# Optimization experiments

Hardware: AMD Instinct MI355X
Metric: run time of the kernel (lower is better)

## Reference

```python
import jax, jax.numpy as jnp
from jax import lax
import numpy as np

D_MODEL = 2048
BATCH = 2
SEQ = 4096
DEPTH = 2
DEC_BATCH = 8
DEC_SEQ = 4
PAST_LEN = 16384
PAGE_SIZE = 128

POOL_WIDTH = D_MODEL // 2
POOL_WINDOWS = (2, 4, 8, 16)
POOL_GROUPS = len(POOL_WINDOWS)
POOL_GROUP_DIM = POOL_WIDTH // POOL_GROUPS
POOL_STATE = max(POOL_WINDOWS) - 1
N_HEADS = 16
HEAD_DIM = 64
N_KV_HEADS = 4
GQA = N_HEADS // N_KV_HEADS
ATT_WIDTH = N_HEADS * HEAD_DIM
KV_WIDTH = N_KV_HEADS * HEAD_DIM
N_KV_ROWS = 4
N_KV_PROJ = 6
BLOCK = 64
TOP_N = 16
WINDOW = 512
Q_BLOCK = 64
N_ATT_GATES = 3
SSM_WIDTH = D_MODEL // 2
SSM_GROUP_DIM = 16
SSM_GROUPS = SSM_WIDTH // SSM_GROUP_DIM
SSM_STATE = 64
DT_MIN = 0.001
DT_MAX = 0.1
N_BRANCH = 3
EPS = 1e-6
NEG = -1e30
FORCE = 1e4
IN_SPLITS = (POOL_WIDTH, POOL_WIDTH, ATT_WIDTH, N_KV_PROJ * KV_WIDTH, N_HEADS * N_ATT_GATES,
             ATT_WIDTH, SSM_WIDTH, SSM_WIDTH, N_BRANCH * D_MODEL)
D_IN = sum(IN_SPLITS)
IN_OFFSETS = tuple(int(v) for v in np.cumsum(IN_SPLITS)[:-1])


def _rmsnorm(x, g):
    x32 = x.astype(jnp.float32)
    y = x32 * lax.rsqrt(jnp.mean(x32 * x32, axis=-1, keepdims=True) + EPS)
    return (y * g.astype(jnp.float32)).astype(x.dtype)


def _pool_mixer(u, prefix, q0, w_pool, pool_scale):
    b, s, _ = u.shape
    ext = jnp.concatenate([prefix.astype(u.dtype), u], axis=1)
    e32 = ext.astype(jnp.float32)
    cs = jnp.cumsum(e32, axis=1)
    cs = jnp.concatenate([jnp.zeros_like(cs[:, :1]), cs], axis=1)
    pos = q0 + jnp.arange(s, dtype=jnp.int32)
    end = POOL_STATE + 1
    means = []
    for gi, w in enumerate(POOL_WINDOWS):
        lo, hi = gi * POOL_GROUP_DIM, (gi + 1) * POOL_GROUP_DIM
        tot = cs[:, end:end + s, lo:hi] - cs[:, end - w:end - w + s, lo:hi]
        cnt = jnp.minimum(pos + 1, w).astype(jnp.float32)
        means.append(tot / cnt[None, :, None])
    diff = jnp.concatenate(means, axis=-1) - e32[:, POOL_STATE:]
    diff = diff.reshape(b, s, POOL_GROUPS, POOL_GROUP_DIM)
    y = jnp.einsum('bsgc,gcd->bsgd', diff, w_pool.astype(jnp.float32)).reshape(b, s, POOL_WIDTH)
    y = y * pool_scale.astype(jnp.float32)
    return y.astype(u.dtype), ext[:, -POOL_STATE:]


def _block_gather(kb, ix):
    return kb[ix]


_gather_bk = jax.vmap(jax.vmap(_block_gather))


def _nsa_mixer(q, kv_new, gate_logits, kv_past, win_prefix, win_pos0, win_keep, pe_cmp, w_phi):
    b, s, _ = q.shape
    f32 = jnp.float32
    t0 = kv_past.shape[1]
    scale = HEAD_DIM ** -0.5
    q = q.reshape(b, s, N_KV_HEADS, GQA, HEAD_DIM)
    kvn = kv_new.reshape(b, s, N_KV_PROJ, N_KV_HEADS, HEAD_DIM)
    full = jnp.concatenate([kv_past.astype(kvn.dtype), kvn[:, :, :N_KV_ROWS]], axis=1)
    t = t0 + s
    nb = -(-t // BLOCK)
    full = jnp.pad(full, ((0, 0), (0, nb * BLOCK - t), (0, 0), (0, 0), (0, 0)))
    blk = full.reshape(b, nb, BLOCK, N_KV_ROWS, N_KV_HEADS, HEAD_DIM)
    kc = jnp.einsum('bnlkd,lde->bnke', blk[:, :, :, 0] + pe_cmp[0][:, None, :], w_phi[0])
    vc = jnp.einsum('bnlkd,lde->bnke', blk[:, :, :, 1] + pe_cmp[1][:, None, :], w_phi[1])
    pos = t0 + jnp.arange(s, dtype=jnp.int32)
    nidx = jnp.arange(nb, dtype=jnp.int32)
    sc = jnp.einsum('bskgd,bnkd->bkgsn', q, kc).astype(f32) * scale
    cvalid = nidx[None, :] < ((pos + 1) // BLOCK)[:, None]
    pc = jax.nn.softmax(jnp.where(cvalid, sc, NEG), axis=-1) * cvalid
    o_cmp = jnp.einsum('bkgsn,bnkd->bskgd', pc.astype(vc.dtype), vc)
    imp = pc.sum(axis=2)
    cur = (pos // BLOCK)[:, None]
    forced = (nidx[None] == 0) | (nidx[None] == cur) | (nidx[None] == cur - 1)
    score = jnp.where(forced, FORCE, jnp.where(nidx[None] < cur, imp, NEG))
    n_sel = min(TOP_N, nb)
    top_val, top_idx = lax.top_k(score, n_sel)
    sel_ok = top_val > NEG / 2
    ks_b = jnp.moveaxis(blk[:, :, :, 2], 3, 1)
    vs_b = jnp.moveaxis(blk[:, :, :, 3], 3, 1)
    kw_full = jnp.concatenate([win_prefix[:, :, 0].astype(kvn.dtype), kvn[:, :, 4]], axis=1)
    vw_full = jnp.concatenate([win_prefix[:, :, 1].astype(kvn.dtype), kvn[:, :, 5]], axis=1)
    lp = win_prefix.shape[1]
    qb = Q_BLOCK if s % Q_BLOCK == 0 else s
    nq = s // qb
    q_blocks = jnp.moveaxis(q.reshape(b, nq, qb, N_KV_HEADS, GQA, HEAD_DIM), 1, 0)
    idx_blocks = jnp.moveaxis(top_idx.reshape(b, N_KV_HEADS, nq, qb, n_sel), 2, 0)
    ok_blocks = jnp.moveaxis(sel_ok.reshape(b, N_KV_HEADS, nq, qb, n_sel), 2, 0)
    pos_blocks = pos.reshape(nq, qb)
    starts = jnp.arange(nq, dtype=jnp.int32) * qb
    coff = jnp.arange(BLOCK, dtype=jnp.int32)
    woff = jnp.arange(lp + qb, dtype=jnp.int32)

    def sparse_block(args):
        qx, ix, ok, pq, st = args
        kg = _gather_bk(ks_b, ix)
        vg = _gather_bk(vs_b, ix)
        ss = jnp.einsum('bqkgd,bkqjcd->bkgqjc', qx, kg).astype(f32) * scale
        kpos = ix[..., None] * BLOCK + coff
        m = ok[..., None] & (kpos <= pq[None, None, :, None, None])
        ss = jnp.where(m[:, :, None], ss, NEG)
        ps = jax.nn.softmax(ss.reshape(ss.shape[:4] + (-1,)), axis=-1).reshape(ss.shape)
        o_sel = jnp.einsum('bkgqjc,bkqjcd->bqkgd', ps.astype(vg.dtype), vg)
        kw = lax.dynamic_slice_in_dim(kw_full, st, lp + qb, axis=1)
        vw = lax.dynamic_slice_in_dim(vw_full, st, lp + qb, axis=1)
        kp = win_pos0 + st + woff
        sw = jnp.einsum('bqkgd,btkd->bkgqt', qx, kw).astype(f32) * scale
        mw = (kp[None] >= 0) & (kp[None] <= pq[:, None]) & (kp[None] > pq[:, None] - WINDOW)
        pw = jax.nn.softmax(jnp.where(mw, sw, NEG), axis=-1)
        o_win = jnp.einsum('bkgqt,btkd->bqkgd', pw.astype(vw.dtype), vw)
        return o_sel, o_win

    o_sel, o_win = lax.map(sparse_block, (q_blocks, idx_blocks, ok_blocks, pos_blocks, starts))
    o_sel = jnp.moveaxis(o_sel, 0, 1).reshape(b, s, N_KV_HEADS, GQA, HEAD_DIM)
    o_win = jnp.moveaxis(o_win, 0, 1).reshape(b, s, N_KV_HEADS, GQA, HEAD_DIM)
    g = jax.nn.sigmoid(gate_logits.astype(f32)).reshape(b, s, N_KV_HEADS, GQA, N_ATT_GATES)
    o = (g[..., 0:1] * o_cmp.astype(f32) + g[..., 1:2] * o_sel.astype(f32)
         + g[..., 2:3] * o_win.astype(f32))
    win_state = jnp.stack([kw_full[:, -win_keep:], vw_full[:, -win_keep:]], axis=2)
    return o.reshape(b, s, ATT_WIDTH).astype(kvn.dtype), kvn[:, :, :N_KV_ROWS], win_state


def _complex_affine_combine(e1, e2):
    a1r, a1i, b1r, b1i = e1
    a2r, a2i, b2r, b2i = e2
    return (a2r * a1r - a2i * a1i, a2r * a1i + a2i * a1r,
            a2r * b1r - a2i * b1i + b2r, a2r * b1i + a2i * b1r + b2i)


def _ssm_mixer(u, h0, lam_re, lam_im, log_step, b_re, b_im, c_re, c_im, d_skip, w_glu):
    b, s, _ = u.shape
    f32 = jnp.float32
    u32 = u.astype(f32).reshape(b, s, SSM_GROUPS, SSM_GROUP_DIM)
    lr, li = lam_re.astype(f32), lam_im.astype(f32)
    dt = jnp.exp(log_step.astype(f32))[:, None]
    mag = jnp.exp(lr * dt)
    ab_re, ab_im = mag * jnp.cos(li * dt), mag * jnp.sin(li * dt)
    den = lr * lr + li * li
    co_re = ((ab_re - 1.0) * lr + ab_im * li) / den
    co_im = (ab_im * lr - (ab_re - 1.0) * li) / den
    br, bi = b_re.astype(f32), b_im.astype(f32)
    bb_re = co_re[..., None] * br - co_im[..., None] * bi
    bb_im = co_re[..., None] * bi + co_im[..., None] * br
    bu_re = jnp.einsum('bsgc,gnc->bsgn', u32, bb_re)
    bu_im = jnp.einsum('bsgc,gnc->bsgn', u32, bb_im)
    h0r, h0i = h0[:, 0].astype(f32), h0[:, 1].astype(f32)
    bu_re = bu_re.at[:, 0].add(ab_re * h0r - ab_im * h0i)
    bu_im = bu_im.at[:, 0].add(ab_re * h0i + ab_im * h0r)
    a_re = jnp.broadcast_to(ab_re, bu_re.shape)
    a_im = jnp.broadcast_to(ab_im, bu_im.shape)
    _, _, hr, hi = lax.associative_scan(_complex_affine_combine, (a_re, a_im, bu_re, bu_im), axis=1)
    y = (jnp.einsum('gcn,bsgn->bsgc', c_re.astype(f32), hr)
         - jnp.einsum('gcn,bsgn->bsgc', c_im.astype(f32), hi))
    y = y.reshape(b, s, SSM_WIDTH) + d_skip.astype(f32) * u.astype(f32)
    z = jax.nn.gelu(y)
    out = z * jax.nn.sigmoid(z @ w_glu.astype(f32))
    new_state = jnp.stack([hr[:, -1], hi[:, -1]], axis=1)
    return out.astype(u.dtype), new_state.astype(h0.dtype)


def _layer(x, kv_past, win_prefix, win_pos0, win_keep, pool_prefix, ssm_h0, lw):
    (g_pre, g_post, w_in, w_pool, pool_scale, pe_cmp, w_phi, lam_re, lam_im, log_step,
     b_re, b_im, c_re, c_im, d_skip, w_glu, w_br_pool, w_br_nsa, w_br_ssm, w_out) = lw
    b, s, _ = x.shape
    q0 = kv_past.shape[1]
    h = _rmsnorm(x, g_pre)
    proj = h @ w_in
    pu, pz, q, kv, ag, az, su, sz, mg = jnp.split(proj, IN_OFFSETS, axis=-1)
    y_pool, pool_state = _pool_mixer(pu, pool_prefix, q0, w_pool, pool_scale)
    y_att, kv_rows, win_state = _nsa_mixer(q, kv, ag, kv_past, win_prefix, win_pos0, win_keep,
                                           pe_cmp, w_phi)
    y_ssm, ssm_state = _ssm_mixer(su, ssm_h0, lam_re, lam_im, log_step, b_re, b_im, c_re, c_im,
                                  d_skip, w_glu)
    br_pool = (y_pool * jax.nn.silu(pz)) @ w_br_pool
    br_att = (y_att * jax.nn.silu(az)) @ w_br_nsa
    br_ssm = (y_ssm * jax.nn.silu(sz)) @ w_br_ssm
    gm = jax.nn.sigmoid(mg.reshape(b, s, N_BRANCH, D_MODEL))
    merged = gm[:, :, 0] * br_pool + gm[:, :, 1] * br_att + gm[:, :, 2] * br_ssm
    out = merged @ w_out
    return x + _rmsnorm(out, g_post), kv_rows, win_state, pool_state, ssm_state


def setup_inputs(seed: int = 0) -> dict:
# ... rest of the reference not shown
```

## Files before the change

kernel.hip:

```cpp
#define MK_PER_PHASE 0
#include <hip/hip_runtime.h>
#include <cstdio>
#include <cstdint>

#ifndef MK_PER_PHASE
#define MK_PER_PHASE 0
#endif

#define LAS __attribute__((address_space(3)))
#define GAS __attribute__((address_space(1)))
typedef unsigned short bf16_t;
typedef short bf16x8 __attribute__((ext_vector_type(8)));
typedef float f32x4 __attribute__((ext_vector_type(4)));
typedef float f32x2 __attribute__((ext_vector_type(2)));
typedef float f32x16 __attribute__((ext_vector_type(16)));
typedef unsigned u32x4 __attribute__((ext_vector_type(4)));
typedef unsigned u32x2 __attribute__((ext_vector_type(2)));
typedef __bf16 bf16x2_t __attribute__((ext_vector_type(2)));

constexpr int DM = 2048, SEQ = 4096, PB = 2, SB = 8, SQ = 4, PAST = 16384;
constexpr int MPT = PB * SEQ;
constexpr int MROWS = MPT + SB * SQ;
constexpr int MPAD = 8448;
constexpr int DIN = 13872, NPROJ = 14080;
// ... 592 lines not shown
    }
}
template <int KP>
__device__ __forceinline__ void skinny_stage(LAS unsigned char* lds, const bf16_t* A, int lda, int tid) {
    constexpr int CH = KP / 8;
#pragma unroll 8
    for (int i = tid; i < 32 * CH; i += NT) { const int r = i / CH, c = i % CH; *(LAS u32x4*)(lds + r * (KP * 2 + 16) + c * 16) = *(const u32x4*)(A + (size_t)r * lda + 8 * c); }
    __syncthreads();
}
template <int KP>
__device__ __forceinline__ void skinny_tile(const LAS unsigned char* lds, const bf16_t* Bt, int ldb, int n0, int kbeg, int klen, int lane, f32x4& d0, f32x4& d1) {
    const int rw = lane & 15, q = lane >> 4;
    const bf16_t* wrow = Bt + (size_t)(n0 + rw) * ldb + 32 * q;
    const LAS unsigned char* a0 = lds + rw * (KP * 2 + 16) + (kbeg + 32 * q) * 2;
    const LAS unsigned char* a1 = a0 + 16 * (KP * 2 + 16);
    d0 = (f32x4){0.f, 0.f, 0.f, 0.f}; d1 = d0;
#pragma unroll 4
    for (int k0 = 0; k0 < klen; k0 += 128) {
        bf16x8 w[4];
#pragma unroll
        for (int s = 0; s < 4; ++s) w[s] = *(const bf16x8*)(wrow + k0 + 8 * s);
#pragma unroll
        for (int s = 0; s < 4; ++s) { const bf16x8 b0 = *(const LAS bf16x8*)(a0 + k0 * 2 + 16 * s), b1 = *(const LAS bf16x8*)(a1 + k0 * 2 + 16 * s);
            d0 = __builtin_amdgcn_mfma_f32_16x16x32_bf16(w[s], b0, d0, 0, 0, 0); d1 = __builtin_amdgcn_mfma_f32_16x16x32_bf16(w[s], b1, d1, 0, 0, 0); }
    }
}

__device__ __forceinline__ void skinny_proj(Frame& F, int l) {
    constexpr int NTASK = NPROJ / 128;
    bf16_t* P = (bf16_t*)(F.ws + WS_P); float* gate = (float*)(F.ws + WS_GATE);
    const bf16_t* W = (const bf16_t*)(F.ws + WS_WIN + l * al1m(SZ_WIN));
    bool staged = false;
    const int ntile = (MPT / 256) * (NPROJ / 256), nlight = (ntile % F.G) ? F.G - (ntile % F.G) : F.G, first = F.G - nlight;
    for (int it = 0; it < 2; ++it) { int task;
        if (F.bid >= first) task = (F.bid - first) + it * nlight; else { if (it) break; task = 2 * nlight + (first - 1 - F.bid); }
        if (task >= NTASK) break;
        if (!staged) { skinny_stage<DM>(F.lds, (const bf16_t*)(F.ws + WS_H) + (size_t)MPT * DM, DM, F.tid); staged = true; }
        const int n0 = task * 128 + F.wave * 16; f32x4 d[2];
        skinny_tile<DM>(F.lds, W, DM, n0, 0, DM, F.lane, d[0], d[1]);
        const int n = n0 + 4 * (F.lane >> 4), pn = n >> 8;
        int mode; if (pn < 4) mode = 0; else if (pn < 8) mode = 1; else if (pn < 12) mode = 5; else if (pn < 16) mode = 3; else if (pn < 18) mode = 0;
        else if (pn < 22) mode = 1; else if (pn < 26) mode = 0; else if (pn < 30) mode = 1; else if (pn < 54) mode = 2; else mode = 4;
#pragma unroll
        for (int tt = 0; tt < 2; ++tt) { const int t = 16 * tt + (F.lane & 15), row = MPT + t; f32x4 v = d[tt];
            if (mode == 4) { const int c = n - C_AG; if (c < 48) {
#pragma unroll
                for (int j = 0; j < 4; ++j) v[j] = sigmoidf_(v[j]);
                *(f32x4*)(gate + (size_t)row * 64 + c) = v; } }
            else {
                if (mode == 3) *(f32x4*)(F.out + O_KVS + ((size_t)l * 32 + t) * 1024 + n - C_CK) = v;
                if (mode == 5) v = v * SM_SCALE_L2E;
                if (mode == 1) {
#pragma unroll
                    for (int j = 0; j < 4; ++j) v[j] = siluf_(v[j]); }
                if (mode == 2) {
#pragma unroll
                    for (int j = 0; j < 4; ++j) v[j] = sigmoidf_(v[j]); }
                *(u32x2*)(P + (size_t)row * NPROJ + n) = pack4(v);
            } }
    }
    __syncthreads();
}
__device__ __forceinline__ void skinny_pool(Frame& F, int l) {
    const bf16_t* P = (const bf16_t*)(F.ws + WS_P); bf16_t* apool = (bf16_t*)(F.ws + WS_ABR);
    const bf16_t* W = (const bf16_t*)(F.ws + WS_WPOOL + l * al1m(SZ_WPOOL)); const float* pscale = FIN(IN_PSCALE) + l * 1024;
    bool staged = false;
    for (int task = F.G - 1 - F.bid; task < 8; task += F.G) {
        if (!staged) { skinny_stage<1024>(F.lds, (const bf16_t*)(F.ws + WS_DIFF) + (size_t)MPT * 1024, 1024, F.tid); staged = true; }
        const int z = task >> 1, n0 = (task & 1) * 128 + F.wave * 16; f32x4 d[2];
        skinny_tile<1024>(F.lds, W + (size_t)z * 65536, 256, n0, z * 256, 256, F.lane, d[0], d[1]);
        const int col = z * 256 + n0 + 4 * (F.lane >> 4);
        const f32x4 ps = *(const f32x4*)(pscale + col);
#pragma unroll
        for (int tt = 0; tt < 2; ++tt) { const int row = MPT + 16 * tt + (F.lane & 15);
            const f32x4 zf = unpack4(*(const u32x2*)(P + (size_t)row * NPROJ + C_PZ + col));
            *(u32x2*)(apool + (size_t)row * 1024 + col) = pack4(d[tt] * ps * zf); }
    }
    __syncthreads();
}
__device__ __forceinline__ void skinny_glu(Frame& F, int l) {
    const bf16_t* P = (const bf16_t*)(F.ws + WS_P); const bf16_t* Z = (const bf16_t*)(F.ws + WS_Z); bf16_t* assm = (bf16_t*)(F.ws + WS_ABR + 2 * SZ_ABR1);
    const bf16_t* W = (const bf16_t*)(F.ws + WS_WGLU + l * al1m(SZ_WGLU));
    bool staged = false;
    for (int task = F.G - 1 - F.bid; task < 8; task += F.G) {
        if (!staged) { skinny_stage<1024>(F.lds, Z + (size_t)MPT * 1024, 1024, F.tid); staged = true; }
        const int n0 = task * 128 + F.wave * 16; f32x4 d[2];
        skinny_tile<1024>(F.lds, W, 1024, n0, 0, 1024, F.lane, d[0], d[1]);
        const int col = n0 + 4 * (F.lane >> 4);
#pragma unroll
        for (int tt = 0; tt < 2; ++tt) { const int row = MPT + 16 * tt + (F.lane & 15);
            const f32x4 zf = unpack4(*(const u32x2*)(Z + (size_t)row * 1024 + col)), sf = unpack4(*(const u32x2*)(P + (size_t)row * NPROJ + C_SZ + col));
            f32x4 v = d[tt];
#pragma unroll
            for (int j = 0; j < 4; ++j) v[j] = zf[j] * sigmoidf_(v[j]) * sf[j];
            *(u32x2*)(assm + (size_t)row * 1024 + col) = pack4(v); }
    }
    __syncthreads();
}
__device__ __forceinline__ void skinny_branch(Frame& F, int l) {
    const bf16_t* P = (const bf16_t*)(F.ws + WS_P); float* brp = (float*)(F.ws + WS_BRP);
    const bf16_t* W = (const bf16_t*)(F.ws + WS_WBR + l * al1m(SZ_WBR));
    for (int task = F.G - 1 - F.bid; task < 48; task += F.G) {
        const int z = task >> 4, n0 = (task & 15) * 128 + F.wave * 16; f32x4 d[2];
        __syncthreads();
        skinny_stage<1024>(F.lds, (const bf16_t*)(F.ws + WS_ABR) + (size_t)z * MPAD * 1024 + (size_t)MPT * 1024, 1024, F.tid);
        skinny_tile<1024>(F.lds, W + (size_t)z * 2048 * 1024, 1024, n0, 0, 1024, F.lane, d[0], d[1]);
        const int col = n0 + 4 * (F.lane >> 4);
#pragma unroll
        for (int tt = 0; tt < 2; ++tt) { const int t = 16 * tt + (F.lane & 15), row = MPT + t;
            const f32x4 gm = unpack4(*(const u32x2*)(P + (size_t)row * NPROJ + C_MG + z * 2048 + col));
            *(f32x4*)(brp + ((size_t)z * 32 + t) * DM + col) = d[tt] * gm; }
    }
    __syncthreads();
}
__device__ __forceinline__ void skinny_out(Frame& F, int l) {
    const float* brp = (const float*)(F.ws + WS_BRP); bf16_t* outb = (bf16_t*)(F.ws + WS_OUTB);
    const bf16_t* W = (const bf16_t*)(F.ws + WS_WOUT + l * al1m(SZ_WOUT));
    bool staged = false;
    for (int task = F.G - 1 - F.bid; task < 64; task += F.G) {
        if (!staged) {
#pragma unroll 4
            for (int i = F.tid; i < 32 * (DM / 4); i += NT) { const int r = i / (DM / 4), c = i % (DM / 4);
                const f32x4 s = *(const f32x4*)(brp + (size_t)r * DM + 4 * c) + *(const f32x4*)(brp + (size_t)(32 + r) * DM + 4 * c) + *(const f32x4*)(brp + (size_t)(64 + r) * DM + 4 * c);
                *(LAS u32x2*)(F.lds + r * (DM * 2 + 16) + c * 8) = pack4(s); }
            __syncthreads(); staged = true; }
        const int tile = F.wave & 1, kq = F.wave >> 1, n0 = task * 32 + tile * 16; f32x4 d[2];
        skinny_tile<DM>(F.lds, W + kq * 512, DM, n0, kq * 512, 512, F.lane, d[0], d[1]);
        __syncthreads();
        LAS f32x4* red = (LAS f32x4*)F.lds;
        red[(F.wave * 2 + 0) * 64 + F.lane] = d[0]; red[(F.wave * 2 + 1) * 64 + F.lane] = d[1];
        staged = false;
        __syncthreads();
        if (kq == 0) {
#pragma unroll
            for (int tt = 0; tt < 2; ++tt) { f32x4 a = d[tt];
#pragma unroll
                for (int k2 = 1; k2 < 4; ++k2) a += red[((2 * k2 + tile) * 2 + tt) * 64 + F.lane];
                *(u32x2*)(outb + (size_t)(MPT + 16 * tt + (F.lane & 15)) * DM + n0 + 4 * (F.lane >> 4)) = pack4(a); } }
        __syncthreads();
    }
    __syncthreads();
}
__device__ __forceinline__ int keypos(int key) { return (key & ~12) | ((key & 4) << 1) | ((key & 8) >> 1); }

template <int W>
__device__ __forceinline__ void pool_diff_load(const bf16_t* P, const float* spool, int m, int c0, f32x4 (&v)[W]) {
    if (m < MPT) {
        const int s = m & (SEQ - 1);
#pragma unroll
        for (int j = 0; j < W; ++j) v[j] = (j <= s) ? unpack4(*(const u32x2*)(P + (size_t)(m - j) * NPROJ + C_PU + c0)) : (f32x4){0.f, 0.f, 0.f, 0.f};
    } else {
        const int b = (m - MPT) >> 2, i = (m - MPT) & 3;
#pragma unroll
        for (int j = 0; j < W; ++j) { const int idx = 15 + i - j;
            v[j] = (idx >= 15) ? unpack4(*(const u32x2*)(P + (size_t)(MPT + b * 4 + idx - 15) * NPROJ + C_PU + c0)) : *(const f32x4*)(spool + ((size_t)b * 15 + idx) * 1024 + c0); }
    }
}
template <int W>
__device__ __forceinline__ void pool_diff_store(bf16_t* D, int m, int c0, const f32x4 (&v)[W]) {
    int cnt = W; if (m < MPT) { const int s = m & (SEQ - 1); cnt = (s + 1 < W) ? s + 1 : W; }
    f32x4 sum = v[0];
#pragma unroll
    for (int j = 1; j < W; ++j) sum += v[j];
    *(u32x2*)(D + (size_t)m * 1024 + c0) = pack4(sum * (1.f / (float)cnt) - v[0]);
}
__device__ __forceinline__ void s2_pool_diff(Frame& F, int l) {
    const bf16_t* P = (const bf16_t*)(F.ws + WS_P); bf16_t* D = (bf16_t*)(F.ws + WS_DIFF);
    const float* spool = FIN(IN_SPOOL) + (size_t)l * SB * 15 * 1024;
    const int c0 = 4 * F.lane;
    for (int m = F.gw; m < MROWS; m += F.ngw) {
        f32x4 v2[2], v4[4], v8[8], v16[16];
        pool_diff_load<2>(P, spool, m, c0, v2); pool_diff_load<4>(P, spool, m, 256 + c0, v4); pool_diff_load<8>(P, spool, m, 512 + c0, v8); pool_diff_load<16>(P, spool, m, 768 + c0, v16);
        pool_diff_store<2>(D, m, c0, v2); pool_diff_store<4>(D, m, 256 + c0, v4); pool_diff_store<8>(D, m, 512 + c0, v8); pool_diff_store<16>(D, m, 768 + c0, v16);
    }
}

__device__ __forceinline__ void store8f(float* dst, const u32x4& x) { float f[8]; unpack8(x, f); *(f32x4*)dst = (f32x4){f[0], f[1], f[2], f[3]}; *(f32x4*)(dst + 4) = (f32x4){f[4], f[5], f[6], f[7]}; }

__device__ __forceinline__ void s2_state_outputs(Frame& F, int l) {
    const bf16_t* P = (const bf16_t*)(F.ws + WS_P);
    const int gt = F.gw * 64 + F.lane, ngt = F.ngw * 64;
    for (int it = gt; it < PB * 15 * 128; it += ngt) { const int c0 = (it & 127) * 8, r = (it >> 7) % 15, b = (it >> 7) / 15;
        store8f(F.out + O_POOLP + (((size_t)l * PB + b) * 15 + r) * 1024 + c0, *(const u32x4*)(P + (size_t)(b * SEQ + SEQ - 15 + r) * NPROJ + C_PU + c0)); }
    for (int it = gt; it < SB * 15 * 128; it += ngt) { const int c0 = (it & 127) * 8, r = (it >> 7) % 15, b = (it >> 7) / 15, e = 4 + r;
        float* dst = F.out + O_POOLS + (((size_t)l * SB + b) * 15 + r) * 1024 + c0;
        if (e < 15) { const float* sp = FIN(IN_SPOOL) + (((size_t)l * SB + b) * 15 + e) * 1024 + c0; *(f32x4*)dst = *(const f32x4*)sp; *(f32x4*)(dst + 4) = *(const f32x4*)(sp + 4); }
        else store8f(dst, *(const u32x4*)(P + (size_t)(MPT + b * 4 + e - 15) * NPROJ + C_PU + c0)); }
    for (int it = gt; it < PB * 512 * 64; it += ngt) { const int c0 = (it & 63) * 8, r = (it >> 6) & 511, b = it >> 15;
// ... 465 lines not shown
__device__ __forceinline__ void sample_pv(const float* base, const bf16_t* Pnew, int pcol, int count, const LAS int* koff, const LAS float* sc, LAS float* part, LAS float* oacc, int tid) {
    const int dq = tid & 15, ks = tid >> 4, per = (count + 31) >> 5, i0 = ks * per, i1 = (i0 + per < count) ? i0 + per : count;
    f32x4 a0 = {0.f, 0.f, 0.f, 0.f}, a1 = a0, a2 = a0, a3 = a0;
#pragma unroll 8
    for (int idx = i0; idx < i1; ++idx) { const int ko = koff[idx];
        f32x4 v = {0.f, 0.f, 0.f, 0.f};
        if (ko >= 0) v = *(const f32x4*)(base + (size_t)ko + 256 + 4 * dq);
        else if (ko != KOFF_INVALID) { const u32x2 x = *(const u32x2*)(Pnew + (size_t)(-1 - ko) * NPROJ + pcol + 256 + 4 * dq); v = (f32x4){bf2f(x.x & 0xffffu), __uint_as_float(x.x & 0xffff0000u), bf2f(x.y & 0xffffu), __uint_as_float(x.y & 0xffff0000u)}; }
        a0 += sc[idx] * v; a1 += sc[1040 + idx] * v; a2 += sc[2080 + idx] * v; a3 += sc[3120 + idx] * v; }
    *(LAS f32x4*)(part + ks * 256 + 4 * dq) = a0; *(LAS f32x4*)(part + ks * 256 + 64 + 4 * dq) = a1; *(LAS f32x4*)(part + ks * 256 + 128 + 4 * dq) = a2; *(LAS f32x4*)(part + ks * 256 + 192 + 4 * dq) = a3;
    __syncthreads();
    if (tid < 256) { float t = 0.f;
#pragma unroll 8
        for (int k = 0; k < 32; ++k) t += part[k * 256 + tid];
        oacc[tid] = t; }
    __syncthreads();
}

__device__ __forceinline__ void nsa_sample_unit(Frame& F, int l, int unit, int part_id) {
    const int tid = F.tid, qi = unit & 3, kvh = (unit >> 2) & 3, b = unit >> 4, row = MPT + b * 4 + qi;
    const bf16_t* P = (const bf16_t*)(F.ws + WS_P); const int* pt = (const int*)FIN(IN_PT);
    LAS float* qv = (LAS float*)(F.lds + SL_Q); LAS float* sc = (LAS float*)(F.lds + SL_SC); LAS float* imp = (LAS float*)(F.lds + SL_IMP); LAS float* red = (LAS float*)(F.lds + SL_RED);
    LAS int* list = (LAS int*)(F.lds + SL_LIST); LAS int* koff = (LAS int*)(F.lds + SL_KOFF); LAS float* part = (LAS float*)(F.lds + SL_PART); LAS float* oacc = (LAS float*)(F.lds + SL_OACC);
    __syncthreads();
    if (tid < 256) qv[tid] = bf2f(P[(size_t)row * NPROJ + C_Q + kvh * 256 + tid]) * (1.f / SM_SCALE_L2E);
    __syncthreads();
    float* soacc = (float*)(F.ws + WS_SOACC) + (size_t)unit * 768;
    if (part_id == 0) {
    {
        const int n = tid & 255, gp = tid >> 8;
        const bf16_t* kr = (const bf16_t*)(F.ws + WS_KCS) + ((size_t)(b * 4 + kvh) * 256 + n) * 64;
        float d0 = 0.f, d1 = 0.f;
#pragma unroll
        for (int j = 0; j < 8; ++j) { const u32x4 x = *(const u32x4*)(kr + 8 * j); float kf[8]; unpack8(x, kf);
#pragma unroll
            for (int e = 0; e < 8; ++e) { d0 += kf[e] * qv[(2 * gp) * 64 + 8 * j + e]; d1 += kf[e] * qv[(2 * gp + 1) * 64 + 8 * j + e]; } }
        sc[(2 * gp) * 1040 + n] = d0 * 0.125f; sc[(2 * gp + 1) * 1040 + n] = d1 * 0.125f;
    }
    __syncthreads();
    block_softmax4(sc, 256, red, tid);
    if (tid < 257) { float v; if (tid == 0 || tid >= 255) v = 1e4f; else v = sc[tid] + sc[1040 + tid] + sc[2080 + tid] + sc[3120 + tid]; imp[tid] = v; }
    {
        const int half = tid >> 8, gd = tid & 255, gh = gd >> 6, d = gd & 63;
        const bf16_t* vt = (const bf16_t*)(F.ws + WS_VCTS) + (size_t)(b * 4 + kvh) * 4 * 4096;
        float a = 0.f;
        for (int tl = 2 * half; tl < 2 * half + 2; ++tl) {
            const bf16_t* vr = vt + (size_t)tl * 4096 + d * 64;
#pragma unroll
            for (int j = 0; j < 8; ++j) { const u32x4 x = *(const u32x4*)(vr + 8 * j); float vf[8]; unpack8(x, vf);
#pragma unroll
                for (int e = 0; e < 8; ++e) a += sc[gh * 1040 + tl * 64 + keypos(8 * j + e)] * vf[e]; } }
        part[half * 256 + gd] = a;
    }
    __syncthreads();
    if (tid < 256) oacc[tid] = part[tid] + part[256 + tid];
    if (tid < 257) { const float si = imp[tid]; int rk = 0;
        for (int j = 0; j < 257; ++j) { const float sj = imp[j]; rk += (sj > si || (sj == si && j < tid)) ? 1 : 0; }
        if (rk < 16) list[rk] = tid; }
    __syncthreads();
    for (int idx = tid; idx < 1024; idx += NT) { const int blk = list[idx >> 6], kk = idx & 63; int ko;
        if (blk < 256) { const int page = pt[b * 128 + (blk >> 1)]; ko = (int)(((((size_t)l * NPOOL + page) * 128 + (blk & 1) * 64 + kk) * 4 + 2) * 256 + kvh * 64); }
        else ko = (kk <= qi) ? -1 - (MPT + b * 4 + kk) : KOFF_INVALID;
        koff[idx] = ko; }
    __syncthreads();
    sample_scores(FIN(IN_CACHE), P, C_SK + kvh * 64, 1024, koff, qv, sc, tid);
    __syncthreads();
    block_softmax4(sc, 1024, red, tid);
    sample_pv(FIN(IN_CACHE), P, C_SK + kvh * 64, 1024, koff, sc, part, oacc + 256, tid);
    soacc[tid] = oacc[tid];
    } else {
    for (int idx = tid; idx < 516; idx += NT) { int ko;
        if (idx < 512) ko = (idx > qi) ? (int)((((size_t)(l * SB + b) * 512 + idx) * 2) * 256 + kvh * 64) : KOFF_INVALID;
        else ko = (idx - 512 <= qi) ? -1 - (MPT + b * 4 + idx - 512) : KOFF_INVALID;
        koff[idx] = ko; }
    __syncthreads();
    sample_scores(FIN(IN_SWIN), P, C_WK + kvh * 64, 516, koff, qv, sc, tid);
    __syncthreads();
    block_softmax4(sc, 516, red, tid);
    sample_pv(FIN(IN_SWIN), P, C_WK + kvh * 64, 516, koff, sc, part, oacc + 512, tid);
    if (tid < 256) soacc[512 + tid] = oacc[512 + tid];
    }
    __syncthreads();
}
__device__ __forceinline__ void sample_combine(Frame& F) {
    const bf16_t* P = (const bf16_t*)(F.ws + WS_P); const float* so = (const float*)(F.ws + WS_SOACC);
    for (int it = F.gw * 64 + F.lane; it < 128 * 256; it += F.ngw * 64) {
        const int unit = it >> 8, t = it & 255, qi = unit & 3, kvh = (unit >> 2) & 3, b = unit >> 4, row = MPT + b * 4 + qi, head = kvh * 4 + (t >> 6), d = t & 63;
        const float* gt = (const float*)(F.ws + WS_GATE) + (size_t)row * 64 + head * 3;
        const float o = gt[0] * so[(size_t)unit * 768 + t] + gt[1] * so[(size_t)unit * 768 + 256 + t] + gt[2] * so[(size_t)unit * 768 + 512 + t];
        ((bf16_t*)(F.ws + WS_ABR + SZ_ABR1))[(size_t)row * 1024 + head * 64 + d] = (bf16_t)f2bf(o * bf2f(P[(size_t)row * NPROJ + C_AZ + head * 64 + d])); }
}

struct SsmPow { float r[4], i[4]; };
__device__ __forceinline__ void ssm_pows(float ar, float ai, SsmPow& p) {
    p.r[0] = ar; p.i[0] = ai;
    p.r[1] = ar * ar - ai * ai; p.i[1] = 2.f * ar * ai;
    p.r[2] = p.r[1] * ar - p.i[1] * ai; p.i[2] = p.r[1] * ai + p.i[1] * ar;
    p.r[3] = p.r[1] * p.r[1] - p.i[1] * p.i[1]; p.i[3] = 2.f * p.r[1] * p.i[1];
}
struct SsmUnit { SsmPow pw[2]; bf16x8 bfr[4]; float alr[2], ali[2]; };
__device__ __forceinline__ void ssm_unit_load(const Frame& F, int l, int g, int lane, SsmUnit& U) {
    const int n32 = lane & 31, h = lane >> 5;
    const float* sab = (const float*)(F.ws + WS_SAB + l * al1m(SZ_SAB)) + (size_t)g * 64 * 4;
    const bf16_t* bb16 = (const bf16_t*)(F.ws + WS_SBB16 + l * al1m(SZ_SBB16)) + (size_t)g * 2 * 64 * 16;
#pragma unroll
    for (int s = 0; s < 2; ++s) { const f32x4 ab = *(const f32x4*)(sab + (n32 + 32 * s) * 4); ssm_pows(ab.x, ab.y, U.pw[s]); U.alr[s] = ab.z; U.ali[s] = ab.w;
        U.bfr[2 * s] = *(const bf16x8*)(bb16 + (size_t)(n32 + 32 * s) * 16 + 8 * h); U.bfr[2 * s + 1] = *(const bf16x8*)(bb16 + (size_t)(64 + n32 + 32 * s) * 16 + 8 * h); }
}
template <bool FIX>
__device__ __forceinline__ void ssm_block32(const bf16x8& au, const SsmUnit& U, float (&Hr)[2], float (&Hi)[2], float (&H1r)[2], float (&H1i)[2], f32x16 (&Dr)[2], f32x16 (&Di)[2], int h) {
    f32x16 z;
#pragma unroll
    for (int i = 0; i < 16; ++i) z[i] = 0.f;
#pragma unroll
    for (int s = 0; s < 2; ++s) { Dr[s] = MFMA32(au, U.bfr[2 * s], z); Di[s] = MFMA32(au, U.bfr[2 * s + 1], z); }
#pragma unroll
    for (int s = 0; s < 2; ++s) {
        const float ar = U.pw[s].r[0], ai = U.pw[s].i[0], a4r = U.pw[s].r[3], a4i = U.pw[s].i[3];
#pragma unroll
        for (int j = 0; j < 4; ++j)
#pragma unroll
            for (int e = 1; e < 4; ++e) { const int i = 4 * j + e;
                const float nr = ar * Dr[s][i - 1] - ai * Di[s][i - 1] + Dr[s][i], ni = ar * Di[s][i - 1] + ai * Dr[s][i - 1] + Di[s][i]; Dr[s][i] = nr; Di[s][i] = ni; }
        float hr = Hr[s], hi = Hi[s];
#pragma unroll
        for (int j = 0; j < 4; ++j) {
            const float ownr = Dr[s][4 * j + 3], owni = Di[s][4 * j + 3], othr = __shfl_xor(ownr, 32), othi = __shfl_xor(owni, 32);
            const float evr = h ? othr : ownr, evi = h ? othi : owni, odr = h ? ownr : othr, odi = h ? owni : othi;
            const float inr0 = hr, ini0 = hi;
            float t = a4r * hr - a4i * hi + evr; hi = a4r * hi + a4i * hr + evi; hr = t;
            if (j == 0) { H1r[s] = hr; H1i[s] = hi; }
            const float inr1 = hr, ini1 = hi;
            t = a4r * hr - a4i * hi + odr; hi = a4r * hi + a4i * hr + odi; hr = t;
            if (FIX) { const float inr = h ? inr1 : inr0, ini = h ? ini1 : ini0;
#pragma unroll
                for (int e = 0; e < 4; ++e) { const int i = 4 * j + e; Dr[s][i] += U.pw[s].r[e] * inr - U.pw[s].i[e] * ini; Di[s][i] += U.pw[s].r[e] * ini + U.pw[s].i[e] * inr; } }
        }
        Hr[s] = hr; Hi[s] = hi;
    }
}
__device__ __forceinline__ bf16x8 ssm_load_au(const bf16_t* P, int m0, int ntok, int g, int lane) {
    const int t = lane & 31, h = lane >> 5;
    if (t < ntok) return *(const bf16x8*)(P + (size_t)(m0 + t) * NPROJ + C_SU + g * 16 + 8 * h);
    return (bf16x8){0, 0, 0, 0, 0, 0, 0, 0};
}
__device__ __forceinline__ void s2_ssm_pass1(Frame& F, int l) {
    const bf16_t* P = (const bf16_t*)(F.ws + WS_P); f32x2* E = (f32x2*)(F.ws + WS_SSME);
    const int lane = F.lane, n32 = lane & 31, h = lane >> 5;
    for (int u = F.gw; u < PB * 64 * SSM_NCH; u += F.ngw) {
        const int b = u >> 11, g = (u >> 5) & 63, ch = u & 31, m0 = b * SEQ + ch * SSM_L;
        SsmUnit U; ssm_unit_load(F, l, g, lane, U);
        float Hr[2] = {0.f, 0.f}, Hi[2] = {0.f, 0.f}, H1r[2], H1i[2];
        bf16x8 au = ssm_load_au(P, m0, 32, g, lane);
#pragma unroll 1
        for (int blk = 0; blk < SSM_L / 32; ++blk) {
            const bf16x8 an = ssm_load_au(P, m0 + 32 * ((blk + 1) & 3), 32, g, lane);
            f32x16 Dr[2], Di[2];
            ssm_block32<false>(au, U, Hr, Hi, H1r, H1i, Dr, Di, h);
            au = an;
        }
        if (h == 0) { f32x2* e = E + ((size_t)(b * 64 + g) * SSM_NCH + ch) * 64; e[n32] = (f32x2){Hr[0], Hi[0]}; e[32 + n32] = (f32x2){Hr[1], Hi[1]}; }
    }
}
__device__ __forceinline__ void s3_ssm_pass2(Frame& F, int l) {
    const bf16_t* P = (const bf16_t*)(F.ws + WS_P); const f32x2* E = (const f32x2*)(F.ws + WS_SSME); bf16_t* Z = (bf16_t*)(F.ws + WS_Z);
    LAS unsigned char* himg = F.lds + 65536 + F.wave * 8960;
    const int lane = F.lane, n32 = lane & 31, h = lane >> 5, tk = lane & 15, cq = lane >> 4;
    for (int u = F.gw; u < PB * 64 * SSM_NCH + SB * 64; u += F.ngw) {
        const bool smp = u >= PB * 64 * SSM_NCH;
        int b, g, ch, m0, nblk, ntok;
        if (!smp) { b = u >> 11; g = (u >> 5) & 63; ch = u & 31; m0 = b * SEQ + ch * SSM_L; nblk = SSM_L / 32; ntok = 32; }
        else { const int su = u - PB * 64 * SSM_NCH; b = su >> 6; g = su & 63; ch = 0; m0 = MPT + b * 4; nblk = 1; ntok = 4; }
        SsmUnit U; ssm_unit_load(F, l, g, lane, U);
        bf16x8 cmf[4];
// ... 45 lines not shown
        if (h == 0) {
            if (smp) { float* o = F.out + O_SSMS + ((size_t)(l * SB + b) * 2 * 64 + g) * 64 + n32;
#pragma unroll
                for (int s = 0; s < 2; ++s) { o[32 * s] = H1r[s]; o[64 * 64 + 32 * s] = H1i[s]; } }
            else if (ch == SSM_NCH - 1) { float* o = F.out + O_SSMP + ((size_t)(l * PB + b) * 2 * 64 + g) * 64 + n32;
#pragma unroll
                for (int s = 0; s < 2; ++s) { o[32 * s] = Hr[s]; o[64 * 64 + 32 * s] = Hi[s]; } }
        }
    }
}
struct Args { const float* in[27]; float* out; unsigned char* ws; int ph_lo, ph_hi; };
constexpr int N_PHASES = 15;

__global__ void __launch_bounds__(NT, 2) fwd_kernel(Args args) {
    extern __shared__ __attribute__((aligned(16))) unsigned char lds_raw[];
    Frame F;
    F.lds = (LAS unsigned char*)lds_raw;
    F.tid = threadIdx.x; F.lane = F.tid & 63; F.wave = __builtin_amdgcn_readfirstlane(F.tid >> 6);
    F.G = gridDim.x; F.bid = blockIdx.x; F.gw = F.bid * NWAVES + F.wave; F.ngw = F.G * NWAVES;
    F.out = args.out; F.ws = args.ws;
    volatile LAS unsigned* misc = (volatile LAS unsigned*)(F.lds + LDS_MISC);
    if (F.tid < 64) misc[F.tid] = 0u;
    __syncthreads();
    const int lo = args.ph_lo, hi = args.ph_hi;
#if MK_PER_PHASE
#define GRID_BAR() do { } while (0)
#else
    XcdBarrier bar = xcd_barrier_post((unsigned*)(F.ws + WS_CTL) + CW_BAR, misc + 8);
#define GRID_BAR() xcd_barrier(bar)
#endif
#ifdef ONLYPH
#define IN(k) ((((k)==0?0:(((k)-1)%7)+1))==ONLYPH && lo <= (k) && (k) < hi)
#else
#define IN(k) (lo <= (k) && (k) < hi)
#endif
#define BOTH(k) (IN(k) && IN((k) + 1))
#ifndef PROBE_PH
#define PROBE_PH -1
#endif
#define REPS(k) _Pragma("unroll 1") for (int rep_ = 0; rep_ < ((PROBE_PH) == (k) ? 2 : 1); ++rep_)
#define PHASE_BEGIN() do { int t_ = threadIdx.x; asm volatile("" : "+v"(t_)); F.tid = t_; F.lane = t_ & 63; F.wave = __builtin_amdgcn_readfirstlane(t_ >> 6); \
    F.gw = F.bid * NWAVES + F.wave; GAS unsigned char* w_ = (GAS unsigned char*)args.ws; asm volatile("" : "+s"(w_)); F.ws = (unsigned char*)w_; \
    GAS float* o_ = (GAS float*)args.out; asm volatile("" : "+s"(o_)); F.out = (float*)o_; } while (0)
    if (IN(0)) { PHASE_BEGIN(); REPS(0) phase_prologue(F); if (BOTH(0)) GRID_BAR(); }
    for (int l = 0; l < 2; ++l) {
        const int p0 = 1 + 7 * l;
        if (IN(p0)) {
            PHASE_BEGIN();
            pg8::Gemm g{(const bf16_t*)(F.ws + WS_H), (const bf16_t*)(F.ws + WS_WIN + l * al1m(SZ_WIN)), DM, DM, DM, 0, 0};
            pg8::TileOrder S; S.init(MPT / 256, NPROJ / 256, 1, 0, F.G, F.bid);
            EpiProj E{(bf16_t*)(F.ws + WS_P), (float*)(F.ws + WS_GATE), F.out, l};
            REPS(1) pg8::gemm_phase(F.lds, g, S, E);
            skinny_proj(F, l);
            if (BOTH(p0)) GRID_BAR();
        }
        if (IN(p0 + 1)) {
            PHASE_BEGIN();
            REPS(2) {
#ifndef SK_A
            REPS(21) s2_compress(F, l);
#endif
            __syncthreads();
#ifndef SK_B
            PHASE_BEGIN();
            REPS(22) s2_ssm_pass1(F, l);
#endif
#ifndef SK_C
            PHASE_BEGIN();
            REPS(23) s2_pool_diff(F, l);
#endif
#ifndef SK_D
            PHASE_BEGIN();
            REPS(24) s2_state_outputs(F, l);
#endif
#ifndef SK_E
            PHASE_BEGIN();
            REPS(25) s2_vt_images(F);
#endif
            }
            if (BOTH(p0 + 1)) GRID_BAR();
        }
        if (IN(p0 + 2)) {
            PHASE_BEGIN();
            REPS(3) {
#ifndef SK_F
            REPS(31) for (int p = F.bid; p < 256; p += F.G) { const int bk = p >> 5, j = p & 31;
#pragma unroll 1
                for (int k2 = 0; k2 < 2; ++k2) nsa_prompt_unit(F, l, bk >> 2, bk & 3, k2 ? j : 63 - j); }
#endif
#ifndef SK_G
            PHASE_BEGIN();
            REPS(32) for (int u = F.bid; u < 256; u += F.G) nsa_sample_unit(F, l, u >> 1, u & 1);
#endif
            __syncthreads();
#ifndef SK_H
            PHASE_BEGIN();
            REPS(33) s3_ssm_pass2(F, l);
#endif
            __syncthreads();
            }
            if (BOTH(p0 + 2)) GRID_BAR();
        }
        if (IN(p0 + 3)) {
            PHASE_BEGIN();
            sample_combine(F);
            REPS(4) {
            const int hg = F.G >> 1;
            if (F.bid < hg) {
                pg8::Gemm g{(const bf16_t*)(F.ws + WS_Z), (const bf16_t*)(F.ws + WS_WGLU + l * al1m(SZ_WGLU)), 1024, 1024, 1024, 0, 0};
                pg8::TileOrder S; S.init(MPT / 256, 4, 1, 0, hg, F.bid);
                EpiGlu E{(bf16_t*)(F.ws + WS_ABR + 2 * SZ_ABR1), (const bf16_t*)(F.ws + WS_P), (const bf16_t*)(F.ws + WS_Z)};
                pg8::gemm_phase(F.lds, g, S, E);
            } else {
                pg8::Gemm g{(const bf16_t*)(F.ws + WS_DIFF), (const bf16_t*)(F.ws + WS_WPOOL + l * al1m(SZ_WPOOL)), 1024, 256, 256, 256, 65536};
                pg8::TileOrder S; S.init(MPT / 256, 1, 4, 0, F.G - hg, F.bid - hg);
                EpiPool E{(bf16_t*)(F.ws + WS_ABR), (const bf16_t*)(F.ws + WS_P), FIN(IN_PSCALE) + l * 1024};
                pg8::gemm_phase(F.lds, g, S, E);
            }
            skinny_glu(F, l); skinny_pool(F, l);
            }
            if (BOTH(p0 + 3)) GRID_BAR();
        }
        if (IN(p0 + 4)) {
            PHASE_BEGIN();
            pg8::Gemm g{(const bf16_t*)(F.ws + WS_ABR), (const bf16_t*)(F.ws + WS_WBR + l * al1m(SZ_WBR)), 1024, 1024, 1024, (size_t)MPAD * 1024, (size_t)2048 * 1024};
            pg8::TileOrder S; S.init(MPT / 256, 8, 3, 1, F.G, F.bid);
            EpiBranch E{(bf16_t*)(F.ws + WS_MERGED), (const bf16_t*)(F.ws + WS_P)};
            REPS(5) { pg8::gemm_phase(F.lds, g, S, E); skinny_branch(F, l); }
            if (BOTH(p0 + 4)) GRID_BAR();
        }
        if (IN(p0 + 5)) {
            PHASE_BEGIN();
            pg8::Gemm g{(const bf16_t*)(F.ws + WS_MERGED), (const bf16_t*)(F.ws + WS_WOUT + l * al1m(SZ_WOUT)), DM, DM, DM, 0, 0};
            pg8::TileOrder S; S.init(MPT / 256, 8, 1, 0, F.G, F.bid);
            EpiOut E{(bf16_t*)(F.ws + WS_OUTB)};
            REPS(6) { pg8::gemm_phase(F.lds, g, S, E); skinny_out(F, l); }
            if (BOTH(p0 + 5)) GRID_BAR();
        }
        if (IN(p0 + 6)) {
            PHASE_BEGIN();
            REPS(7) phase_norm(F, l);
            if (BOTH(p0 + 6)) GRID_BAR();
        }
    }
#undef IN
#undef BOTH
}

extern "C" void kernel_launch(void* const* d_in, const int* in_sizes, int n_in, void* d_out, int out_size, void* d_ws, size_t ws_size, hipStream_t stream) {
    static int grid = 0;
    if (grid == 0) {
        if (n_in != 27 || out_size != (int)O_TOTAL || ws_size < WS_END) { fprintf(stderr, "kernel_launch: unexpected problem shape (n_in %d, out %d, ws %zu < %zu)\n", n_in, out_size, ws_size, (size_t)WS_END); grid = -1; return; }
        int dev = 0, cus = 0, per_cu = 0;
        if (hipGetDevice(&dev) != hipSuccess || hipDeviceGetAttribute(&cus, hipDeviceAttributeMultiprocessorCount, dev) != hipSuccess) { grid = -1; return; }
        if (hipFuncSetAttribute((const void*)fwd_kernel, hipFuncAttributeMaxDynamicSharedMemorySize, LDS_BYTES) != hipSuccess) { fprintf(stderr, "kernel_launch: hipFuncSetAttribute failed\n"); grid = -1; return; }
        if (hipOccupancyMaxActiveBlocksPerMultiprocessor(&per_cu, (const void*)fwd_kernel, NT, LDS_BYTES) != hipSuccess || per_cu < 1)
            fprintf(stderr, "kernel_launch: note: occupancy query reports %d workgroups per CU\n", per_cu);
        (void)hipGetLastError();
        grid = cus;
    }
    if (grid < 0) return;
    if (hipMemsetAsync((char*)d_ws + WS_CTL, 0, CTL_ZERO_BYTES, stream) != hipSuccess) return;
    Args a{};
    for (int i = 0; i < 27; ++i) a.in[i] = (const float*)d_in[i];
    a.out = (float*)d_out; a.ws = (unsigned char*)d_ws;
#if MK_PER_PHASE
    for (int k = 0; k < N_PHASES; ++k) { a.ph_lo = k; a.ph_hi = k + 1; hipLaunchKernelGGL(fwd_kernel, dim3(grid), dim3(NT), LDS_BYTES, stream, a); }
#else
    a.ph_lo = 0; a.ph_hi = N_PHASES;
    hipLaunchKernelGGL(fwd_kernel, dim3(grid), dim3(NT), LDS_BYTES, stream, a);
#endif
    const hipError_t le = hipPeekAtLastError();
    if (le != hipSuccess) fprintf(stderr, "kernel_launch: launch failed: %s\n", hipGetErrorName(le));
}
```

Before: 2.315 ms.

## Move SSM pass2 to own phase and co-schedule NSA with GLU/pool GEMMs

The SSM second pass gets its own phase. The NSA prompt and sample attention units now run in the same grid phase as the GLU and pooling GEMMs, so those no longer wait behind a barrier. The separate sample_combine step is removed: the gated combine of the three attention outputs is fused into the LDS staging of the skinny branch projection. Blocks are split between the GLU and pool GEMMs by an interleaved index mapping, and the skinny GLU tasks are shifted to other blocks. This adds more complex indexing and the PROBE_PH-dependent loop bounds, which makes the phase logic harder to verify.

```diff
diff --git a/kernel.hip b/kernel.hip
--- a/kernel.hip
+++ b/kernel.hip
@@ -698,7 +698,8 @@
     const bf16_t* P = (const bf16_t*)(F.ws + WS_P); const bf16_t* Z = (const bf16_t*)(F.ws + WS_Z); bf16_t* assm = (bf16_t*)(F.ws + WS_ABR + 2 * SZ_ABR1);
     const bf16_t* W = (const bf16_t*)(F.ws + WS_WGLU + l * al1m(SZ_WGLU));
     bool staged = false;
-    for (int task = F.G - 1 - F.bid; task < 8; task += F.G) {
+    for (int task = F.G - 9 - F.bid; task < 8; task += F.G) {
+        if (task < 0) continue;
         if (!staged) { skinny_stage<1024>(F.lds, Z + (size_t)MPT * 1024, 1024, F.tid); staged = true; }
         const int n0 = task * 128 + F.wave * 16; f32x4 d[2];
         skinny_tile<1024>(F.lds, W, 1024, n0, 0, 1024, F.lane, d[0], d[1]);
@@ -711,6 +712,22 @@
             for (int j = 0; j < 4; ++j) v[j] = zf[j] * sigmoidf_(v[j]) * sf[j];
             *(u32x2*)(assm + (size_t)row * 1024 + col) = pack4(v); }
     }
+    __syncthreads();
+}
+__device__ __forceinline__ void skinny_stage_att(Frame& F) {
+    const bf16_t* P = (const bf16_t*)(F.ws + WS_P); const float* so = (const float*)(F.ws + WS_SOACC); const float* gate = (const float*)(F.ws + WS_GATE);
+#pragma unroll 2
+    for (int i = F.tid; i < 32 * 128; i += NT) { const int r = i >> 7, c = i & 127, head = c >> 3, d0 = (c & 7) * 8, row = MPT + r;
+        const int unit = (r >> 2) * 16 + (head >> 2) * 4 + (r & 3);
+        const float* sp = so + (size_t)unit * 768 + (head & 3) * 64 + d0; const float* gt = gate + (size_t)row * 64 + head * 3;
+        const float g0 = gt[0], g1 = gt[1], g2 = gt[2];
+        float zf[8]; unpack8(*(const u32x4*)(P + (size_t)row * NPROJ + C_AZ + head * 64 + d0), zf);
+        f32x4 o[2];
+#pragma unroll
+        for (int h = 0; h < 2; ++h) { const f32x4 a = *(const f32x4*)(sp + 4 * h), b = *(const f32x4*)(sp + 256 + 4 * h), w = *(const f32x4*)(sp + 512 + 4 * h);
+#pragma unroll
+            for (int j = 0; j < 4; ++j) o[h][j] = (g0 * a[j] + g1 * b[j] + g2 * w[j]) * zf[4 * h + j]; }
+        *(LAS u32x4*)(F.lds + r * (1024 * 2 + 16) + c * 16) = pack8(o[0], o[1]); }
     __syncthreads();
 }
 __device__ __forceinline__ void skinny_branch(Frame& F, int l) {
@@ -719,7 +736,8 @@
     for (int task = F.G - 1 - F.bid; task < 48; task += F.G) {
         const int z = task >> 4, n0 = (task & 15) * 128 + F.wave * 16; f32x4 d[2];
         __syncthreads();
-        skinny_stage<1024>(F.lds, (const bf16_t*)(F.ws + WS_ABR) + (size_t)z * MPAD * 1024 + (size_t)MPT * 1024, 1024, F.tid);
+        if (z == 1) skinny_stage_att(F);
+        else skinny_stage<1024>(F.lds, (const bf16_t*)(F.ws + WS_ABR) + (size_t)z * MPAD * 1024 + (size_t)MPT * 1024, 1024, F.tid);
         skinny_tile<1024>(F.lds, W + (size_t)z * 2048 * 1024, 1024, n0, 0, 1024, F.lane, d[0], d[1]);
         const int col = n0 + 4 * (F.lane >> 4);
 #pragma unroll
@@ -1351,14 +1369,6 @@
     }
     __syncthreads();
 }
-__device__ __forceinline__ void sample_combine(Frame& F) {
-    const bf16_t* P = (const bf16_t*)(F.ws + WS_P); const float* so = (const float*)(F.ws + WS_SOACC);
-    for (int it = F.gw * 64 + F.lane; it < 128 * 256; it += F.ngw * 64) {
-        const int unit = it >> 8, t = it & 255, qi = unit & 3, kvh = (unit >> 2) & 3, b = unit >> 4, row = MPT + b * 4 + qi, head = kvh * 4 + (t >> 6), d = t & 63;
-        const float* gt = (const float*)(F.ws + WS_GATE) + (size_t)row * 64 + head * 3;
-        const float o = gt[0] * so[(size_t)unit * 768 + t] + gt[1] * so[(size_t)unit * 768 + 256 + t] + gt[2] * so[(size_t)unit * 768 + 512 + t];
-        ((bf16_t*)(F.ws + WS_ABR + SZ_ABR1))[(size_t)row * 1024 + head * 64 + d] = (bf16_t)f2bf(o * bf2f(P[(size_t)row * NPROJ + C_AZ + head * 64 + d])); }
-}
 
 struct SsmPow { float r[4], i[4]; };
 __device__ __forceinline__ void ssm_pows(float ar, float ai, SsmPow& p) {
@@ -1570,6 +1580,12 @@
         }
         if (IN(p0 + 2)) {
             PHASE_BEGIN();
+            REPS(33) s3_ssm_pass2(F, l);
+            __syncthreads();
+            if (BOTH(p0 + 2)) GRID_BAR();
+        }
+        if (IN(p0 + 3)) {
+            PHASE_BEGIN();
             REPS(3) {
 #ifndef SK_F
             REPS(31) for (int p = F.bid; p < 256; p += F.G) { const int bk = p >> 5, j = p & 31;
@@ -1578,34 +1594,29 @@
 #endif
 #ifndef SK_G
             PHASE_BEGIN();
-            REPS(32) for (int u = F.bid; u < 256; u += F.G) nsa_sample_unit(F, l, u >> 1, u & 1);
+            for (int uu = F.bid; uu < (((PROBE_PH) == 35 || (PROBE_PH) == 36 || (PROBE_PH) == 32) ? 512 : 256); uu += F.G) { const int u = uu & 255, part = (u >> 3) & 1;
+                if (uu >= 256 && (PROBE_PH) != 32 && (PROBE_PH) != 35 + part) continue;
+                nsa_sample_unit(F, l, (u & 7) | ((u >> 4) << 3), part); }
 #endif
             __syncthreads();
-#ifndef SK_H
             PHASE_BEGIN();
-            REPS(33) s3_ssm_pass2(F, l);
-#endif
-            __syncthreads();
-            }
-            if (BOTH(p0 + 2)) GRID_BAR();
-        }
-        if (IN(p0 + 3)) {
-            PHASE_BEGIN();
-            sample_combine(F);
             REPS(4) {
-            const int hg = F.G >> 1;
-            if (F.bid < hg) {
+            const int hi = (F.bid >> 3) & 1, idx = (F.bid >> 4) * 8 + (F.bid & 7);
+            const int n1 = (F.G >> 4) * 8 + ((F.G & 15) > 8 ? (F.G & 15) - 8 : 0), n0 = F.G - n1;
+            if (hi || n1 == 0) {
                 pg8::Gemm g{(const bf16_t*)(F.ws + WS_Z), (const bf16_t*)(F.ws + WS_WGLU + l * al1m(SZ_WGLU)), 1024, 1024, 1024, 0, 0};
-                pg8::TileOrder S; S.init(MPT / 256, 4, 1, 0, hg, F.bid);
+                pg8::TileOrder S; if (n1) S.init(MPT / 256, 4, 1, 0, n1, idx); else S.init(MPT / 256, 4, 1, 0, F.G, F.bid);
                 EpiGlu E{(bf16_t*)(F.ws + WS_ABR + 2 * SZ_ABR1), (const bf16_t*)(F.ws + WS_P), (const bf16_t*)(F.ws + WS_Z)};
                 pg8::gemm_phase(F.lds, g, S, E);
-            } else {
+            }
+            if (!hi) {
                 pg8::Gemm g{(const bf16_t*)(F.ws + WS_DIFF), (const bf16_t*)(F.ws + WS_WPOOL + l * al1m(SZ_WPOOL)), 1024, 256, 256, 256, 65536};
-                pg8::TileOrder S; S.init(MPT / 256, 1, 4, 0, F.G - hg, F.bid - hg);
+                pg8::TileOrder S; S.init(MPT / 256, 1, 4, 0, n0, idx);
                 EpiPool E{(bf16_t*)(F.ws + WS_ABR), (const bf16_t*)(F.ws + WS_P), FIN(IN_PSCALE) + l * 1024};
                 pg8::gemm_phase(F.lds, g, S, E);
             }
             skinny_glu(F, l); skinny_pool(F, l);
+            }
             }
             if (BOTH(p0 + 3)) GRID_BAR();
         }
```

Result: no change. 2.300 ms (-0.7%).
